# Optimization experiments

Hardware: AMD Instinct MI355X
Metric: run time of the kernel (lower is better)

## Reference

```python
import math
import jax
import jax.numpy as jnp
from jax import lax

D_MODEL = 1024
BATCH = 2
SEQ = 8192
DEPTH = 2

GRID_W = 64
CTX_LEN = 256

F32 = jnp.float32
NORM_EPS = 1e-6

DN_ALPHA = (2.0 * DEPTH) ** 0.25
DN_BETA = (8.0 * DEPTH) ** -0.25

MLA_HEADS = 8
MLA_NOPE = 64
MLA_ROPE = 32
MLA_V = 64
MLA_Q_LORA = 384
MLA_KV_LORA = 256
MLA_SCALE = (MLA_NOPE + MLA_ROPE) ** -0.5
ROPE_BASE = 10000.0
Q_BLOCK = 128

S5_WIDTH = 512
S5_GROUP = 16
S5_GROUPS = S5_WIDTH // S5_GROUP
S5_STATE = 64
S5_DT_MIN = 1e-3
S5_DT_MAX = 1e-1

EVEN_IN = MLA_Q_LORA + MLA_KV_LORA + MLA_ROPE + S5_WIDTH
EVEN_MIX = MLA_HEADS * MLA_V + S5_WIDTH

HG_HEADS = 8
HG_DK = 128
HG_DV = D_MODEL // HG_HEADS
HG_WIDTH = HG_HEADS * HG_DK
HG_VWIDTH = HG_HEADS * HG_DV
HG_IN = 3 * HG_WIDTH + 2 * HG_VWIDTH
HG_CHUNK = 64

FFN_HIDDEN = 2816
CONV_WIDTH = 3

N_EVEN = (DEPTH + 1) // 2
N_ODD = DEPTH // 2


def _layer_norm(x, g, b):
    xf = x.astype(F32)
    mu = jnp.mean(xf, -1, keepdims=True)
    var = jnp.mean(jnp.square(xf - mu), -1, keepdims=True)
    y = (xf - mu) * lax.rsqrt(var + NORM_EPS)
    return (y * g.astype(F32) + b.astype(F32)).astype(x.dtype)


def _rms_norm(x, g):
    xf = x.astype(F32)
    y = xf * lax.rsqrt(jnp.mean(jnp.square(xf), -1, keepdims=True) + NORM_EPS)
    return (y * g.astype(F32)).astype(x.dtype)


def _axial_rope_tables(length):
    rows = length // GRID_W
    row = jnp.repeat(jnp.arange(rows, dtype=F32), GRID_W)
    col = jnp.tile(jnp.arange(GRID_W, dtype=F32), rows)
    n_freq = MLA_ROPE // 4
    inv = ROPE_BASE ** (-jnp.arange(n_freq, dtype=F32) / n_freq)
    ar = row[:, None] * inv
    ac = col[:, None] * inv
    ang = jnp.concatenate([ar, ar, ac, ac], axis=-1)
    return jnp.cos(ang), jnp.sin(ang)


def _rope(x, cos, sin):
    xs = x.reshape(x.shape[:-1] + (2, 2, MLA_ROPE // 4))
    rot = jnp.stack([-xs[..., 1, :], xs[..., 0, :]], axis=-2).reshape(x.shape)
    return (x * cos + rot * sin).astype(x.dtype)


def _mla_qkv(cq, ckv, kr, q_norm, w_uq, kv_norm, w_ukv, rope):
    b, l = cq.shape[:2]
    q = (_rms_norm(cq, q_norm) @ w_uq).reshape(b, l, MLA_HEADS, MLA_NOPE + MLA_ROPE)
    kv = (_rms_norm(ckv, kv_norm) @ w_ukv).reshape(b, l, MLA_HEADS, MLA_NOPE + MLA_V)
    q_nope, q_rope = q[..., :MLA_NOPE], q[..., MLA_NOPE:]
    k_nope, v = kv[..., :MLA_NOPE], kv[..., MLA_NOPE:]
    if rope is not None:
        cos, sin = rope
        q_rope = _rope(q_rope, cos[:, None], sin[:, None])
        kr = _rope(kr, cos, sin)
    q = jnp.concatenate([q_nope, q_rope], -1)
    k = jnp.concatenate([k_nope, jnp.broadcast_to(kr[:, :, None, :], (b, l, MLA_HEADS, MLA_ROPE))], -1)
    return q, k, v


def _softmax_attend(q, k, v):
    s = jnp.einsum('bqhd,bkhd->bhqk', q, k, preferred_element_type=F32) * MLA_SCALE
    p = jax.nn.softmax(s, axis=-1).astype(v.dtype)
    return jnp.einsum('bhqk,bkhd->bqhd', p, v)


def _blocked_attend(q, k, v):
    b, l, h, d = q.shape
    qb = q.reshape(b, l // Q_BLOCK, Q_BLOCK, h, d).transpose(1, 0, 2, 3, 4)
    ob = lax.map(lambda qq: _softmax_attend(qq, k, v), qb)
    return ob.transpose(1, 0, 2, 3, 4).reshape(b, l, h, v.shape[-1])


def _s5_discretize(lam_re, lam_im, log_dt, b_re, b_im):
    lam_re, lam_im = lam_re.astype(F32), lam_im.astype(F32)
    dt = jnp.exp(log_dt.astype(F32))[:, None]
    mag = jnp.exp(lam_re * dt)
    lb_re = mag * jnp.cos(lam_im * dt)
    lb_im = mag * jnp.sin(lam_im * dt)
    den = lam_re * lam_re + lam_im * lam_im
    nr = lb_re - 1.0
    fr = (nr * lam_re + lb_im * lam_im) / den
    fi = (lb_im * lam_re - nr * lam_im) / den
    b_re, b_im = b_re.astype(F32), b_im.astype(F32)
    bb_re = fr[..., None] * b_re - fi[..., None] * b_im
    bb_im = fr[..., None] * b_im + fi[..., None] * b_re
    return lb_re, lb_im, bb_re, bb_im


def _s5_combine(e1, e2):
    a1r, a1i, b1r, b1i = e1
    a2r, a2i, b2r, b2i = e2
    return (a2r * a1r - a2i * a1i,
            a2r * a1i + a2i * a1r,
            a2r * b1r - a2i * b1i + b2r,
            a2r * b1i + a2i * b1r + b2i)


def _s5_states(u, lb_re, lb_im, bb_re, bb_im, h0):
    x_re = jnp.einsum('blgp,gnp->blgn', u, bb_re)
    x_im = jnp.einsum('blgp,gnp->blgn', u, bb_im)
    if h0 is not None:
        h_re, h_im = h0
        x_re = x_re.at[:, 0].add(lb_re * h_re - lb_im * h_im)
        x_im = x_im.at[:, 0].add(lb_re * h_im + lb_im * h_re)
    a_re = jnp.broadcast_to(lb_re, x_re.shape)
    a_im = jnp.broadcast_to(lb_im, x_im.shape)
    _, _, s_re, s_im = lax.associative_scan(_s5_combine, (a_re, a_im, x_re, x_im), axis=1)
    return s_re, s_im


def _s5_bidirectional(u, disc, c_re, c_im, h0s, need_out):
    y = None
    finals = []
    for d in range(2):
        ud = u if d == 0 else jnp.flip(u, 1)
        s_re, s_im = _s5_states(ud, *disc[d], None if h0s is None else h0s[d])
        finals.append((s_re[:, -1], s_im[:, -1]))
        if need_out:
            yd = (jnp.einsum('blgn,gpn->blgp', s_re, c_re[d].astype(F32))
                  - jnp.einsum('blgn,gpn->blgp', s_im, c_im[d].astype(F32)))
            yd = yd if d == 0 else jnp.flip(yd, 1)
            y = yd if y is None else y + yd
    return y, finals


def _even_mixer(u_ctx, u_lat, w_in, q_norm, w_uq, kv_norm, w_ukv, lam_re, lam_im, log_dt,
                b_re, b_im, c_re, c_im, d_skip, w_glu, w_out, need_ctx):
    cuts = [MLA_Q_LORA, MLA_Q_LORA + MLA_KV_LORA, MLA_Q_LORA + MLA_KV_LORA + MLA_ROPE]
    cq_c, ckv_c, kr_c, s_c = jnp.split(u_ctx @ w_in, cuts, axis=-1)
    cq_l, ckv_l, kr_l, s_l = jnp.split(u_lat @ w_in, cuts, axis=-1)
    b, l = u_lat.shape[:2]
    lc = u_ctx.shape[1]
    rope = _axial_rope_tables(l)
    q_c, k_c, v_c = _mla_qkv(cq_c, ckv_c, kr_c, q_norm, w_uq, kv_norm, w_ukv, None)
    q_l, k_l, v_l = _mla_qkv(cq_l, ckv_l, kr_l, q_norm, w_uq, kv_norm, w_ukv, rope)
    k_all = jnp.concatenate([k_c, k_l], axis=1)
    v_all = jnp.concatenate([v_c, v_l], axis=1)
    att_l = _blocked_attend(q_l, k_all, v_all).reshape(b, l, MLA_HEADS * MLA_V)
    disc = [_s5_discretize(lam_re[d], lam_im[d], log_dt[d], b_re[d], b_im[d]) for d in range(2)]
    us_c = s_c.astype(F32).reshape(b, lc, S5_GROUPS, S5_GROUP)
    us_l = s_l.astype(F32).reshape(b, l, S5_GROUPS, S5_GROUP)
    ys_c, fin_c = _s5_bidirectional(us_c, disc, c_re, c_im, None, need_ctx)
    ys_l, _ = _s5_bidirectional(us_l, disc, c_re, c_im, fin_c, True)
    d_g = d_skip.astype(F32).reshape(S5_GROUPS, S5_GROUP)

    def s5_out(y, us):
        z = (y + d_g * us).reshape(us.shape[0], us.shape[1], S5_WIDTH)
        z = jax.nn.gelu(z).astype(u_lat.dtype)
        return z * jax.nn.sigmoid(z @ w_glu)

    y_lat = jnp.concatenate([att_l, s5_out(ys_l, us_l)], -1) @ w_out
    y_ctx = None
    if need_ctx:
        att_c = _softmax_attend(q_c, k_c, v_c).reshape(b, lc, MLA_HEADS * MLA_V)
        y_ctx = jnp.concatenate([att_c, s5_out(ys_c, us_c)], -1) @ w_out
    return y_ctx, y_lat


def _hgrn_chunk_scan(q, k, v, logf, s0):
    b, l, h, _ = q.shape
    nc = l // HG_CHUNK

    def to_chunks(t):
        return t.reshape(b, nc, HG_CHUNK, h, t.shape[-1]).transpose(1, 0, 3, 2, 4)

    tri = jnp.tril(jnp.ones((HG_CHUNK, HG_CHUNK), dtype=bool))[:, :, None]

    def step(state, xs):
        qc, kc, vc, gc = xs
        cum = jnp.cumsum(gc, axis=-2)
        last = cum[..., -1:, :]
        dec = jnp.exp(jnp.where(tri, cum[..., :, None, :] - cum[..., None, :, :], -jnp.inf))
        scores = jnp.einsum('bhtk,bhsk,bhtsk->bhts', qc, kc, dec)
        o = (jnp.einsum('bhts,bhsv->bhtv', scores, vc)
             + jnp.einsum('bhtk,bhkv->bhtv', qc * jnp.exp(cum), state))
        state = (jnp.exp(last)[..., 0, :, None] * state
                 + jnp.einsum('bhsk,bhsv->bhkv', kc * jnp.exp(last - cum), vc))
        return state, o

    s_fin, o = lax.scan(step, s0, (to_chunks(q), to_chunks(k), to_chunks(v), to_chunks(logf)))
    o = o.transpose(1, 0, 3, 2, 4).reshape(b, l, h, v.shape[-1])
    return o, s_fin


def _hgrn_final_state(k, v, logf):
    tail = jnp.flip(jnp.cumsum(jnp.flip(logf, 1), axis=1), 1) - logf
    return jnp.einsum('blhk,blhv->bhkv', k * jnp.exp(tail), v)


def _odd_mixer(u_ctx, u_lat, w_in, lb, norm_g, w_out, need_ctx):
    cuts = [HG_WIDTH, 2 * HG_WIDTH, 3 * HG_WIDTH, 3 * HG_WIDTH + HG_VWIDTH]

    def prep(u):
        bb, ll = u.shape[:2]
        q, ff, fb, i, g = jnp.split(u @ w_in, cuts, axis=-1)
        heads = lambda t: t.astype(F32).reshape(bb, ll, HG_HEADS, -1)
        dirs = []
        for d, fpre in enumerate((ff, fb)):
            lbd = lb[d].reshape(HG_HEADS, HG_DK)
            f = lbd + (1.0 - lbd) * jax.nn.sigmoid(heads(fpre))
            dirs.append((1.0 - f, jnp.log(f)))
        return heads(q), heads(i), g, dirs

    q_c, v_c, g_c, dirs_c = prep(u_ctx)
    q_l, v_l, g_l, dirs_l = prep(u_lat)
    ident = lambda t: t
    flip = lambda t: jnp.flip(t, 1)
    o_c = None
    o_l = None
    for d in range(2):
        fl = ident if d == 0 else flip
        k_c, lf_c = dirs_c[d]
        k_l, lf_l = dirs_l[d]
        if need_ctx:
            s0 = jnp.zeros((u_ctx.shape[0], HG_HEADS, HG_DK, HG_DV), F32)
            oc, s_c = _hgrn_chunk_scan(fl(q_c), fl(k_c), fl(v_c), fl(lf_c), s0)
# ... rest of the reference not shown
```

## Files before the change

kernel.hip:

```cpp
#include <hip/hip_runtime.h>
#include <cstdio>
#include <cstdint>
#include <cmath>
namespace pg8 {
#define PG8_LAS __attribute__((address_space(3)))
typedef unsigned short bf16_t;
typedef short bf16x8 __attribute__((ext_vector_type(8)));
typedef float f32x4 __attribute__((ext_vector_type(4)));
typedef unsigned u32x4 __attribute__((ext_vector_type(4)));
constexpr int BM = 256, BK = 64, HALF = 128, HTB = HALF * BK * 2  , STAGE_BYTES = 8 * HTB, NXCD = 8, WGM = 8;

__host__ __device__ __forceinline__ int lds_byte(int r, int c) { const int st = (r >> 4) * 2 + (c >> 5), rr = r & 15, cc = c & 31, ob = rr * 64 + cc * 2; return st * 1024 + (ob ^ (((ob >> 9) & 1) << 5)); }
__host__ __device__ __forceinline__ void stage_rc(int b, int& R, int& C) { const int st = b / 1024, sb = b % 1024, swz = sb ^ (((sb >> 9) & 1) << 5); R = (st >> 1) * 16 + swz / 64; C = (st & 1) * 32 + (swz % 64) / 2; }
__host__ __device__ __forceinline__ int perm32(int rho) { const int n = rho >> 4, i = rho & 15; return 8 * (i >> 2) + 4 * n + (i & 3); }

struct Unit { int pm, pn; };
struct Gemm { const bf16_t* A; const bf16_t* Bt; int M, N, K, lda, ldb; };

struct StaticOrder {
    int nM, nN, nwg, G, c;
    __host__ __device__ void init(int M, int N, int G_, int c_) { nM = M / BM; nN = N / BM; nwg = nM * nN; G = G_; c = c_; }
    __host__ __device__ bool next(int i, Unit& u) const {
        const long L = (long)i * G + c; if (L >= nwg) return false;
        int wgid = (int)L; { const int q = nwg / NXCD, r = nwg % NXCD, xcd = wgid % NXCD, off = wgid / NXCD; wgid = (xcd < r ? xcd * (q + 1) : r * (q + 1) + (xcd - r) * q) + off; }
        const int nig = WGM * nN, gid = wgid / nig, fm = gid * WGM, gsz = (nM - fm) < WGM ? (nM - fm) : WGM;
        u.pm = fm + ((wgid % nig) % gsz); u.pn = (wgid % nig) / gsz; return true;
    }
    __device__ __forceinline__ void a_ready(const Unit&) const {}
    __device__ __forceinline__ void done(const Unit&) const {}
};

__device__ __forceinline__ unsigned cvt_pk_bf16(float lo, float hi) { unsigned r; asm volatile("v_cvt_pk_bf16_f32 %0, %1, %2" : "=v"(r) : "v"(lo), "v"(hi)); return r; }
template <class F> struct Epi8 {
    static constexpr bool PERM = true, AFTER_DRAIN = false; F f;
    __device__ __forceinline__ void operator()(const f32x4 (&acc)[2][2][4][2], const Unit& u, int wr, int wc, int fr, int fq) const {
        const int row0 = u.pm * BM + wr * 64 + fr, col0 = u.pn * BM + wc * 32 + 8 * fq;
#pragma unroll
        for (int ai = 0; ai < 2; ++ai)
#pragma unroll
            for (int m = 0; m < 4; ++m)
#pragma unroll
                for (int bj = 0; bj < 2; ++bj) { f(row0 + ai * HALF + m * 16, col0 + bj * HALF, acc[ai][bj][m][0], acc[ai][bj][m][1]); __builtin_amdgcn_sched_barrier(0); }
    }
};
template <class F> struct Epi4 {
    static constexpr bool PERM = false, AFTER_DRAIN = false; F f;
    __device__ __forceinline__ void operator()(const f32x4 (&acc)[2][2][4][2], const Unit& u, int wr, int wc, int fr, int fq) const {
        const int row0 = u.pm * BM + wr * 64 + fr, col0 = u.pn * BM + wc * 32 + 4 * fq;
#pragma unroll
        for (int ai = 0; ai < 2; ++ai)
#pragma unroll
            for (int m = 0; m < 4; ++m)
#pragma unroll
                for (int bj = 0; bj < 2; ++bj)
#pragma unroll
                    for (int n = 0; n < 2; ++n) { f(row0 + ai * HALF + m * 16, col0 + bj * HALF + n * 16, acc[ai][bj][m][n]); __builtin_amdgcn_sched_barrier(0); }
    }
};
template <class Epi, class Sched, bool ALIGN_EPI = false, bool SP2 = false>
__device__ __forceinline__ void gemm_phase(PG8_LAS unsigned char* lds, const Gemm g, const Sched& S, const Epi& E) {
    int tid_ = threadIdx.x; asm volatile("" : "+v"(tid_));
    const int tid = tid_, wid = __builtin_amdgcn_readfirstlane(tid >> 6), lane = tid & 63, wr = wid >> 2, wc = wid & 3, fr = lane & 15, fq = lane >> 4;
    const int K = g.K, nt = K / BK;
    unsigned voffA[2], voffB[2];
#pragma unroll
    for (int i = 0; i < 2; ++i) { int R, C; stage_rc(tid * 16 + i * 8192, R, C); const int Rb = Epi::PERM ? ((R & ~31) + perm32(R & 31)) : R;
        voffA[i] = (unsigned)(R * g.lda + C) * 2u; voffB[i] = (unsigned)(Rb * g.ldb + C) * 2u; }
    const size_t kstep = (size_t)(BK * 2);
    const size_t hstepA = (size_t)HALF * g.lda * 2, hstepB = (size_t)HALF * g.ldb * 2;
    const size_t tstepA = 2 * hstepA, tstepB = 2 * hstepB;
    const unsigned ldsw = (unsigned)wid * 1024u;
    const int aoff = lds_byte(wr * 64 + fr, fq * 8), boff = lds_byte(wc * 32 + fr, fq * 8);
#define PG8_SA(b, h) (((b) * 2 + (h)) * HTB)
#define PG8_SB(b, h) ((4 + (b) * 2 + (h)) * HTB)
#define PG8_STAGE(bufoff, gbase, voff) do { _Pragma("unroll") for (int _i = 0; _i < 2; ++_i) \
        __builtin_amdgcn_global_load_lds((const unsigned*)((const char*)(gbase) + (voff)[_i]), (PG8_LAS unsigned*)(lds + (bufoff) + ldsw + _i * 8192), 16, 0, 0); } while (0)
#define PG8_LDA(dst, b, h) do { _Pragma("unroll") for (int m = 0; m < 4; ++m) _Pragma("unroll") for (int k = 0; k < 2; ++k) dst[m][k] = *(const PG8_LAS bf16x8*)(lds + PG8_SA(b, h) + aoff + m * 2048 + k * 1024); } while (0)
#define PG8_LDB(dst, b, h) do { _Pragma("unroll") for (int n = 0; n < 2; ++n) _Pragma("unroll") for (int k = 0; k < 2; ++k) dst[n][k] = *(const PG8_LAS bf16x8*)(lds + PG8_SB(b, h) + boff + n * 2048 + k * 1024); } while (0)
#define PG8_MMA(ai, bj, At, Bt) do { __builtin_amdgcn_s_setprio(1); _Pragma("unroll") for (int m = 0; m < 4; ++m) _Pragma("unroll") for (int n = 0; n < 2; ++n) _Pragma("unroll") for (int k = 0; k < 2; ++k) \
        acc[ai][bj][m][n] = __builtin_amdgcn_mfma_f32_16x16x32_bf16(Bt[n][k], At[m][k], acc[ai][bj][m][n], 0, 0, 0); __builtin_amdgcn_s_setprio(0); } while (0)
#define PG8_WAIT_V(n) asm volatile("s_waitcnt vmcnt(" #n ")" ::: "memory")
#define PG8_WAIT_L(n) asm volatile("s_waitcnt lgkmcnt(" #n ")" ::: "memory")
#define PG8_BAR __builtin_amdgcn_s_barrier()
#define PG8_SCHED __builtin_amdgcn_sched_barrier(0)
    Unit cur, nxt; int ui = 0;
    if (!S.next(0, cur)) return;
    f32x4 acc[2][2][4][2];
#pragma unroll
    for (int a = 0; a < 2; ++a)
#pragma unroll
        for (int b = 0; b < 2; ++b)
#pragma unroll
            for (int m = 0; m < 4; ++m)
#pragma unroll
                for (int n = 0; n < 2; ++n) acc[a][b][m][n] = (f32x4){0.f, 0.f, 0.f, 0.f};
    bf16x8 At[4][2], B0[2][2], B1[2][2];
    const char* cA = (const char*)g.A + (size_t)cur.pm * tstepA; const char* cB = (const char*)g.Bt + (size_t)cur.pn * tstepB;
    S.a_ready(cur);
    if constexpr (SP2) {
        PG8_STAGE(PG8_SB(0, 0), cB, voffB); PG8_STAGE(PG8_SB(0, 1), cB + hstepB, voffB); PG8_STAGE(PG8_SA(0, 0), cA, voffA); PG8_STAGE(PG8_SA(0, 1), cA + hstepA, voffA);
        if (wr == 1) PG8_BAR;
        PG8_WAIT_V(2); PG8_BAR;
        PG8_STAGE(PG8_SB(1, 0), cB + kstep, voffB); PG8_STAGE(PG8_SA(1, 0), cA + kstep, voffA); PG8_STAGE(PG8_SB(1, 1), cB + hstepB + kstep, voffB);
        PG8_WAIT_V(6); PG8_BAR;
    } else {
        PG8_STAGE(PG8_SB(0, 0), cB, voffB); PG8_STAGE(PG8_SA(0, 0), cA, voffA); PG8_STAGE(PG8_SB(0, 1), cB + hstepB, voffB); PG8_STAGE(PG8_SA(0, 1), cA + hstepA, voffA);
        if (wr == 1) PG8_BAR;
        PG8_WAIT_V(4); PG8_BAR;
        PG8_STAGE(PG8_SB(1, 0), cB + kstep, voffB); PG8_STAGE(PG8_SA(1, 0), cA + kstep, voffA); PG8_STAGE(PG8_SB(1, 1), cB + hstepB + kstep, voffB);
// ... 176 lines not shown
}
__device__ __forceinline__ void xcd_barrier_complete(unsigned* bar, unsigned x, unsigned& nloc, unsigned& nx) {
    const unsigned G = gridDim.x * gridDim.y * gridDim.z;
    unsigned sum, cnt, mine, sp = 0u;
    for (;;) {
        sum = 0u; cnt = 0u; mine = 0u;
#pragma unroll
        for (unsigned j = 0; j < 16; ++j) { const unsigned c = xb_ld(&bar[XB_XCNT(j)]); sum += c; cnt += (c > 0u) ? 1u : 0u; mine = (j == x) ? c : mine; }
        if (sum == G) break;
        __builtin_amdgcn_s_sleep(1);
        if ((++sp & 255u) == 0u) { if (xb_ld(&bar[XB_TMO])) break; if (sp > XB_SPIN_CAP) { atomicAdd(&bar[XB_TMO], 1u); break; } }
    }
    nloc = mine > 0u ? mine : 1u; nx = cnt > 0u ? cnt : 1u;
}

__device__ __forceinline__ void xcd_barrier(const XcdBarrier& b) {
    asm volatile("s_waitcnt vmcnt(0)" ::: "memory");
    __syncthreads();
    if (threadIdx.x == 0) {
        unsigned* bar = b.bar;
        __builtin_amdgcn_s_waitcnt(0);
        unsigned nloc = b.st[0], nx = b.st[1];
        if (nloc == 0u) { xcd_barrier_complete(bar, b.x, nloc, nx); b.st[0] = nloc; b.st[1] = nx; }
        const unsigned old = xb_add(&bar[XB_XSUB(b.x)], 1u);
        const unsigned gen = old / nloc;
        if (old + 1u == (gen + 1u) * nloc) {
            __builtin_amdgcn_fence(__ATOMIC_RELEASE, "agent");
            asm volatile("s_waitcnt vmcnt(0)" ::: "memory");
            const unsigned og = xb_add(&bar[XB_TOP], 1u);
            const unsigned tg = og / nx;
            if (og + 1u == (tg + 1u) * nx) xb_add(&bar[XB_TOPGEN], 1u);
            else XB_SPIN(xb_ld(&bar[XB_TOPGEN]) == tg, bar);
            __builtin_amdgcn_fence(__ATOMIC_ACQUIRE, "agent");
            xb_add(&bar[XB_XGEN(b.x)], 1u);
            asm volatile("s_waitcnt vmcnt(0)" ::: "memory");
        } else {
            XB_SPIN(xb_ld(&bar[XB_XGEN(b.x)]) == gen, bar);
            __builtin_amdgcn_fence(__ATOMIC_ACQUIRE, "agent");
            asm volatile("s_waitcnt vmcnt(0)" ::: "memory");
        }
    }
    __syncthreads();
}


struct Frame {
    LAS unsigned char* lds;
    int tid, lane, wave, vcu, G;
};
constexpr int PTR_OFF = LDSCTL_OFF + 1024;
__device__ __forceinline__ const float* inp(const Frame& F, int i) {
    const LAS unsigned* p = (const LAS unsigned*)(F.lds + PTR_OFF) + 2 * i;
    const unsigned lo = __builtin_amdgcn_readfirstlane(p[0]), hi = __builtin_amdgcn_readfirstlane(p[1]);
    return (const float*)(((unsigned long long)hi << 32) | lo);
}
__device__ __forceinline__ unsigned char* ws_(const Frame& F) { return (unsigned char*)inp(F, 31); }
__device__ __forceinline__ float* out_(const Frame& F) { return (float*)inp(F, 32); }
__device__ __forceinline__ int modrow_of(int m) { return m < TL ? (m >> 13) : 2; }
__device__ __forceinline__ const float* xin_row(const Frame& F, int m) { return m < TL ? inp(F, 0) + (size_t)m * D : inp(F, 2) + (size_t)(m - TL) * D; }
__device__ __forceinline__ float* xres_row(const Frame& F, int m) { return m < TL ? out_(F) + (size_t)m * D : (float*)(ws_(F) + WS_XC) + (size_t)(m - TL) * D; }
__device__ __forceinline__ const float* modvec(const Frame& F, int layer, int mr, int part) { return (const float*)(ws_(F) + WS_MOD) + (size_t)(layer * 3 + mr) * 6144 + part * 1024; }

__device__ __forceinline__ void tr_item(const float* W, int ldw, int k0, int n0, bf16* dst, int dpitch, LAS float* scr, int lane) {
    { f32x4 v[8];
#pragma unroll
      for (int i = 0; i < 8; ++i) v[i] = *(const GAS f32x4*)(W + (size_t)(k0 + 8 * i + (lane >> 3)) * ldw + n0 + 4 * (lane & 7));
#pragma unroll
      for (int i = 0; i < 8; ++i) { LAS float* d = scr + (8 * i + (lane >> 3)) * 33 + 4 * (lane & 7); d[0] = v[i].x; d[1] = v[i].y; d[2] = v[i].z; d[3] = v[i].w; } }
    LDS_WAIT(); asm volatile("" ::: "memory");
    const int c = lane & 7;
#pragma unroll
    for (int j = 0; j < 4; ++j) { const int n = (lane >> 3) + 8 * j; const LAS float* s = scr + (8 * c) * 33 + n;
        v4u o; o.x = pk2(s[0 * 33], s[1 * 33]); o.y = pk2(s[2 * 33], s[3 * 33]); o.z = pk2(s[4 * 33], s[5 * 33]); o.w = pk2(s[6 * 33], s[7 * 33]);
        *(GAS v4u*)(dst + (size_t)n * dpitch + 8 * c) = o; }
    LDS_WAIT(); asm volatile("" ::: "memory");
}
__device__ __forceinline__ bool tr_plain(int& r, const float* W, int K, int N, bf16* WT, LAS float* scr, int lane) {
    const int nblk = N / 32, cnt = (K / 64) * nblk;
    if (r >= cnt) { r -= cnt; return false; }
    const int kb = r / nblk, nb = r % nblk;
    tr_item(W, N, 64 * kb, 32 * nb, WT + (size_t)(32 * nb) * K + 64 * kb, K, scr, lane); return true;
}
__device__ __forceinline__ bool tr_ffn1(int& r, const float* W, bf16* WT, LAS float* scr, int lane) {
    const int nblk = 5632 / 32, cnt = 16 * nblk;
    if (r >= cnt) { r -= cnt; return false; }
    const int kb = r / nblk, nb = r % nblk, n0 = 32 * nb, half = n0 / FFH, j = n0 % FFH, drow = (j >> 7) * 256 + half * 128 + (j & 127);
    tr_item(W, 5632, 64 * kb, n0, WT + (size_t)drow * 1024 + 64 * kb, 1024, scr, lane); return true;
}
__device__ __forceinline__ void p0_prologue(Frame& F) {
    {
        LAS float* sv = (LAS float*)(F.lds + RING_OFF);
        LAS float* red = sv + 3072;
        for (int i = F.tid; i < 3072; i += 512) { const int r = i >> 10, k = i & 1023; const float cv = (r < 2) ? inp(F, 1)[r * 1024 + k] : inp(F, 3)[k]; sv[i] = cv / (1.0f + __expf(-cv)); }
        __syncthreads();
        for (int it = blockIdx.x; it < 192; it += F.G) {
            const int layer = it / 96, cg = it % 96, col = cg * 64 + F.lane, k0 = F.wave * 128;
            const float* w = inp(F, 4) + ((size_t)layer * 1024 + k0) * 6144 + col;
            float a0 = 0.f, a1 = 0.f, a2 = 0.f;
#pragma unroll 16
            for (int k = 0; k < 128; ++k) { const float wv = w[(size_t)k * 6144]; a0 += sv[k0 + k] * wv; a1 += sv[1024 + k0 + k] * wv; a2 += sv[2048 + k0 + k] * wv; }
            red[(F.wave * 3 + 0) * 64 + F.lane] = a0; red[(F.wave * 3 + 1) * 64 + F.lane] = a1; red[(F.wave * 3 + 2) * 64 + F.lane] = a2;
            __syncthreads();
            if (F.tid < 192) { const int r = F.tid >> 6, l = F.tid & 63; float s = inp(F, 5)[layer * 6144 + cg * 64 + l];
#pragma unroll
                for (int wv = 0; wv < 8; ++wv) s += red[(wv * 3 + r) * 64 + l];
                ((float*)(ws_(F) + WS_MOD))[(size_t)(layer * 3 + r) * 6144 + cg * 64 + l] = s; }
            __syncthreads();
// ... 394 lines not shown
                if (hi == 0) wsf[r32] = alpha;
#pragma unroll
                for (int r = 0; r < 16; ++r) { const float a = wsf[crow(r, hi)]; o0[r] *= a; o1[r] *= a; }
            }
            float sum = 0.f;
#pragma unroll
            for (int kb = 0; kb < 4; ++kb)
#pragma unroll
                for (int r = 0; r < 16; ++r) { p[kb][r] = __builtin_amdgcn_exp2f(p[kb][r] - m_run); sum += p[kb][r]; }
            l_run += sum;
#pragma unroll
            for (int kb = 0; kb < 4; ++kb) {
                const bf16x8_t pa = pack_frag(p[kb], 0), pb = pack_frag(p[kb], 8);
                const LAS unsigned char* vp = Vl + (kb >> 1) * 128 + (kb & 1) * 64;
                o0 = __builtin_amdgcn_mfma_f32_32x32x16_bf16(pa, *(const LAS bf16x8_t*)(vp), o0, 0, 0, 0);
                o0 = __builtin_amdgcn_mfma_f32_32x32x16_bf16(pb, *(const LAS bf16x8_t*)(vp + 32), o0, 0, 0, 0);
                o1 = __builtin_amdgcn_mfma_f32_32x32x16_bf16(pa, *(const LAS bf16x8_t*)(vp + 32 * AT_VP), o1, 0, 0, 0);
                o1 = __builtin_amdgcn_mfma_f32_32x32x16_bf16(pb, *(const LAS bf16x8_t*)(vp + 32 * AT_VP + 32), o1, 0, 0, 0);
            }
            if (more) {
#pragma unroll
                for (int i = 0; i < 3; ++i) *(LAS v4u*)(L + AT_K0 + nxt * AT_KB + kl[i]) = na[i];
#pragma unroll
                for (int i = 0; i < 2; ++i) *(LAS v4u*)(L + AT_V0 + nxt * AT_VB + vl[i]) = nv[i]; }
            __syncthreads();
        }
        l_run += __shfl_xor(l_run, 32);
        if (hi == 0) wsf[r32] = 1.0f / l_run;
#pragma unroll
        for (int r = 0; r < 16; ++r) { const int q = crow(r, hi); const float inv = wsf[q];
            bf16* op = MIX + (size_t)(m0 + wave * 32 + q) * D + h * 64 + r32;
            op[0] = (bf16)f2bf(o0[r] * inv); op[32] = (bf16)f2bf(o1[r] * inv); }
    }
}

constexpr int HG_QT = 0, HG_KT = 17408, HG_KH = 34816, HG_VT = 53248, HG_ST = 71680, HG_DEC = 106496, HG_TOT = 107008;
constexpr int HG_NSC = 17;
constexpr size_t WS_SD = 231 * MiB;
constexpr size_t WS_DECS = WS_SD + 18 * MiB;
static_assert(WS_DECS + 32 * 17 * 128 * 4 <= WS_END, "hgrn ws");
template <bool OUT>
__device__ __forceinline__ void hgrn_pass(Frame& F, int b, int h, int dir, int sc, f32x16 (&st)[2], float& dsum) {
    LAS unsigned char* L = F.lds + RING_OFF;
    unsigned char* ws = ws_(F);
    const int tid = F.tid, lane = F.lane, r32 = lane & 31, hh = lane >> 5, wave = F.wave;
    const int k = tid & 127, tg = tid >> 7;
    const int nch = sc == 0 ? 4 : 8; const size_t rowbase = sc == 0 ? (size_t)TL + b * CTXL : (size_t)b * SEQ + (size_t)(sc - 1) * 512;
    const bf16* QF = (const bf16*)(ws + WS_QFFI);
    const float lb = ((const float*)(ws + WS_LBV))[dir * 1024 + h * 128 + k];
    const int colf = 1024 * (1 + dir) + h * 128 + k, colq = h * 128 + k, colv = 3072 + h * 128 + k;
    const int dvb = wave & 3, jb = wave >> 2;
    bf16 rq[16], rf[16], rv[16];
#define HG_LOAD(ci) do { const int cc_ = dir ? nch - 1 - (ci) : (ci); const int tl0_ = dir ? 63 - 16 * tg : 16 * tg; \
        const bf16* pf_ = QF + (rowbase + 64 * cc_ + tl0_) * 4096 + colf; const bf16* pv_ = pf_ + (colv - colf); const bf16* pq_ = pf_ + (colq - colf); const long stp_ = dir ? -4096 : 4096; \
        _Pragma("unroll") for (int jj = 0; jj < 16; ++jj) { rf[jj] = *pf_; rv[jj] = *pv_; if (OUT) rq[jj] = *pq_; pf_ += stp_; pv_ += stp_; pq_ += stp_; asm volatile("" : "+v"(pf_), "+v"(pv_), "+v"(pq_)); } } while (0)
    HG_LOAD(0);
    for (int ci = 0; ci < nch; ++ci) {
        const int cc = dir ? nch - 1 - ci : ci;
        float cum[16], kk[16];
        { float run = 0.f;
#pragma unroll
          for (int jj = 0; jj < 16; ++jj) { const float f = lb + (1.f - lb) * sigmoidf_(bf2f(rf[jj])); run += __log2f(f); cum[jj] = run; kk[jj] = 1.f - f; }
          ((LAS float*)(L + HG_TOT))[tg * 128 + k] = run; }
        __syncthreads();
        { const LAS float* tot = (const LAS float*)(L + HG_TOT) + k; const float t0 = tot[0], t1 = tot[128], t2 = tot[256], t3 = tot[384];
          const float pre = tg == 0 ? 0.f : (tg == 1 ? t0 : (tg == 2 ? t0 + t1 : t0 + t1 + t2)), total = (t0 + t1) + (t2 + t3);
          if (tg == 0) { ((LAS float*)(L + HG_DEC))[k] = __builtin_amdgcn_exp2f(total); dsum += total; }
#define HG_KH(jj) (kk[jj] * __builtin_amdgcn_exp2f(total - (pre + cum[jj])))
#define HG_PKV(a, b_) ((unsigned)rv[a] | ((unsigned)rv[b_] << 16))
          if (OUT) {
#pragma unroll
              for (int jj = 0; jj < 16; ++jj) { const float c = pre + cum[jj]; const int j = 16 * tg + jj;
                  *(LAS bf16*)(L + HG_QT + j * 272 + k * 2) = (bf16)f2bf(bf2f(rq[jj]) * __builtin_amdgcn_exp2f(c)); *(LAS bf16*)(L + HG_KT + j * 272 + k * 2) = (bf16)f2bf(kk[jj] * __builtin_amdgcn_exp2f(-c)); } }
          v4u w0, w1;
          w0.x = pk2(HG_KH(0), HG_KH(1)); w0.y = pk2(HG_KH(2), HG_KH(3)); w0.z = pk2(HG_KH(8), HG_KH(9)); w0.w = pk2(HG_KH(10), HG_KH(11));
          w1.x = pk2(HG_KH(4), HG_KH(5)); w1.y = pk2(HG_KH(6), HG_KH(7)); w1.z = pk2(HG_KH(12), HG_KH(13)); w1.w = pk2(HG_KH(14), HG_KH(15));
          *(LAS v4u*)(L + HG_KH + k * 144 + tg * 32) = w0; *(LAS v4u*)(L + HG_KH + k * 144 + tg * 32 + 16) = w1;
          w0.x = HG_PKV(0, 1); w0.y = HG_PKV(2, 3); w0.z = HG_PKV(8, 9); w0.w = HG_PKV(10, 11);
          w1.x = HG_PKV(4, 5); w1.y = HG_PKV(6, 7); w1.z = HG_PKV(12, 13); w1.w = HG_PKV(14, 15);
          *(LAS v4u*)(L + HG_VT + k * 144 + tg * 32) = w0; *(LAS v4u*)(L + HG_VT + k * 144 + tg * 32 + 16) = w1; }
#undef HG_KH
#undef HG_PKV
        if (ci + 1 < nch) HG_LOAD(ci + 1);
        __syncthreads();
        if (OUT) {
            f32x16 oacc;
#pragma unroll
            for (int r = 0; r < 16; ++r) oacc[r] = 0.f;
            const LAS unsigned char* qrow = L + HG_QT + (32 * jb + r32) * 272 + hh * 16;
            const LAS unsigned char* srow = L + HG_ST + (32 * dvb + r32) * 272 + hh * 16;
            const LAS unsigned char* vrow = L + HG_VT + (32 * dvb + r32) * 144 + hh * 16;
#pragma unroll
            for (int ks = 0; ks < 8; ++ks) oacc = __builtin_amdgcn_mfma_f32_32x32x16_bf16(*(const LAS bf16x8_t*)(qrow + ks * 32), *(const LAS bf16x8_t*)(srow + ks * 32), oacc, 0, 0, 0);
            {
                f32x16 at;
#pragma unroll
                for (int r = 0; r < 16; ++r) at[r] = 0.f;
                const LAS unsigned char* krow = L + HG_KT + r32 * 272 + hh * 16;
#pragma unroll
                for (int ks = 0; ks < 8; ++ks) at = __builtin_amdgcn_mfma_f32_32x32x16_bf16(*(const LAS bf16x8_t*)(krow + ks * 32), *(const LAS bf16x8_t*)(qrow + ks * 32), at, 0, 0, 0);
                if (jb == 0) {
#pragma unroll
                    for (int r = 0; r < 16; ++r) if (crow(r, hh) > r32) at[r] = 0.f; }
                oacc = __builtin_amdgcn_mfma_f32_32x32x16_bf16(pack_frag(at, 0), *(const LAS bf16x8_t*)(vrow + 0), oacc, 0, 0, 0);
                oacc = __builtin_amdgcn_mfma_f32_32x32x16_bf16(pack_frag(at, 8), *(const LAS bf16x8_t*)(vrow + 32), oacc, 0, 0, 0);
            }
            if (jb == 1) {
// ... 96 lines not shown
    __device__ __forceinline__ void operator()(int row, int col, f32x4 v0, f32x4 v1) const {
        v4u w; w.x = pg8::cvt_pk_bf16(v0[0], v0[1]); w.y = pg8::cvt_pk_bf16(v0[2], v0[3]); w.z = pg8::cvt_pk_bf16(v1[0], v1[1]); w.w = pg8::cvt_pk_bf16(v1[2], v1[3]);
        if (col < 672) *(GAS v4u*)(cqkv + (size_t)row * CQKV_LD + col) = w;
        else if (col < EVEN_IN) { const int c = col - 672; *(GAS v4u*)(ug + ((size_t)(c >> 4) * TT + row) * 16 + (c & 15)) = w; }
    }
};
struct FBf16 {
    bf16* o; int ld;
    __device__ __forceinline__ void operator()(int row, int col, f32x4 v0, f32x4 v1) const {
        v4u w; w.x = pg8::cvt_pk_bf16(v0[0], v0[1]); w.y = pg8::cvt_pk_bf16(v0[2], v0[3]); w.z = pg8::cvt_pk_bf16(v1[0], v1[1]); w.w = pg8::cvt_pk_bf16(v1[2], v1[3]);
        *(GAS v4u*)(o + (size_t)row * ld + col) = w;
    }
};
struct FGlu {
    const bf16* z; bf16* mix;
    __device__ __forceinline__ void operator()(int row, int col, f32x4 v0, f32x4 v1) const {
        float zz[8]; unpack8(*(const GAS v4u*)(z + (size_t)row * 512 + col), zz);
        float o[8];
#pragma unroll
        for (int j = 0; j < 4; ++j) { o[j] = zz[j] * sigmoidf_(v0[j]); o[4 + j] = zz[4 + j] * sigmoidf_(v1[j]); }
        *(GAS v4u*)(mix + (size_t)row * D + 512 + col) = pack8(o);
    }
};
struct FQ {
    bf16* qb; const float* rope;
    __device__ __forceinline__ void operator()(int row, int col, f32x4 v0, f32x4 v1) const {
        float x[8] = {v0[0], v0[1], v0[2], v0[3], v1[0], v1[1], v1[2], v1[3]}, p[8];
#pragma unroll
        for (int j = 0; j < 8; ++j) p[j] = __shfl_xor(x[j], 16);
        const bool isctx = row >= TL; const int b = isctx ? ((row - TL) >> 8) : (row >> 13), t = isctx ? ((row - TL) & 255) : (row & 8191), tq = isctx ? SEQ + t : t;
        const int h = col / 96, d = col - h * 96;
        if (d >= 64 && !isctx) { const int idx = d - 64, a = idx >> 4, half = (idx >> 3) & 1, pos = a ? (t & 63) : (t >> 6);
#pragma unroll
            for (int f = 0; f < 8; ++f) { const float cs = rope[2 * (pos * 8 + f)], sn = rope[2 * (pos * 8 + f) + 1]; x[f] = half ? x[f] * cs + p[f] * sn : x[f] * cs - p[f] * sn; } }
#pragma unroll
        for (int j = 0; j < 8; ++j) x[j] *= QSCALE;
        *(GAS v4u*)(qb + ((size_t)(b * 8 + h) * TQK + tq) * 96 + d) = pack8(x);
        asm volatile("" ::: "memory");
    }
};
struct FKV {
    bf16* kb; bf16* vb;
    __device__ __forceinline__ void operator()(int row, int col, f32x4 v0, f32x4 v1) const {
        v4u w; w.x = pg8::cvt_pk_bf16(v0[0], v0[1]); w.y = pg8::cvt_pk_bf16(v0[2], v0[3]); w.z = pg8::cvt_pk_bf16(v1[0], v1[1]); w.w = pg8::cvt_pk_bf16(v1[2], v1[3]);
        const bool isctx = row >= TL; const int b = isctx ? ((row - TL) >> 8) : (row >> 13), t = isctx ? ((row - TL) & 255) : (row & 8191), tk = isctx ? t : CTXL + t;
        const int h = col >> 7, e = col & 127;
        if (e < 64) *(GAS v4u*)(kb + ((size_t)(b * 8 + h) * TQK + tk) * 96 + e) = w;
        else { const int kk = tk & 63, pos = (kk & 48) | (kk & 3) | ((kk & 4) << 1) | ((kk & 8) >> 1);
            bf16* p = vb + (((size_t)(b * 8 + h) * (TQK / 64) + (tk >> 6)) * 64 + (e - 64)) * 64 + pos;
            p[0] = (bf16)(w.x & 0xffffu); p[64] = (bf16)(w.x >> 16); p[128] = (bf16)(w.y & 0xffffu); p[192] = (bf16)(w.y >> 16);
            p[256] = (bf16)(w.z & 0xffffu); p[320] = (bf16)(w.z >> 16); p[384] = (bf16)(w.w & 0xffffu); p[448] = (bf16)(w.w >> 16); }
    }
};
struct FResid {
    float* xl; float* xc; const float* gate;
    int first; int row_off;
    __device__ __forceinline__ void operator()(int row_, int col, f32x4 v) const {
        const int row = row_ + row_off;
        const f32x4 gv = *(const GAS f32x4*)(gate + (size_t)modrow_of(row) * 6144 + col);
        if (row < TL) { float* xp = xl + (size_t)row * D + col; const f32x4 xo = *(const GAS f32x4*)xp; *(GAS f32x4*)xp = (first ? xo * DN_ALPHA : xo) + gv * v; }
        else { float* xp = xc + (size_t)(row - TL) * D + col; *(GAS f32x4*)xp = *(const GAS f32x4*)xp + gv * v; }
    }
};
struct FHgIn {
    bf16* qffi; bf16* g;
    __device__ __forceinline__ void operator()(int row, int col, f32x4 v0, f32x4 v1) const {
        v4u w; w.x = pg8::cvt_pk_bf16(v0[0], v0[1]); w.y = pg8::cvt_pk_bf16(v0[2], v0[3]); w.z = pg8::cvt_pk_bf16(v1[0], v1[1]); w.w = pg8::cvt_pk_bf16(v1[2], v1[3]);
        if (col < 4096) *(GAS v4u*)(qffi + (size_t)row * 4096 + col) = w; else *(GAS v4u*)(g + (size_t)row * D + (col - 4096)) = w;
    }
};
struct EpiConvGate {
    static constexpr bool PERM = true, AFTER_DRAIN = false;
    bf16* hg; bf16* ab; bf16* gb; const float* cw; const float* cb;
    __device__ __forceinline__ void operator()(const pg8::f32x4 (&acc)[2][2][4][2], const pg8::Unit& u, int wr, int wc, int fr, int fq) const {
        const int hc0 = 128 * u.pn + 32 * wc + 8 * fq;
#pragma unroll
        for (int ai = 0; ai < 2; ++ai) {
            const int rowbase = u.pm * 256 + 128 * ai + 64 * wr, g64 = rowbase >> 6;
#pragma unroll
            for (int n = 0; n < 2; ++n) {
                const int hc = hc0 + 4 * n;
                const f32x4 w0 = *(const GAS f32x4*)(cw + hc), w1 = *(const GAS f32x4*)(cw + FFH + hc), w2 = *(const GAS f32x4*)(cw + 2 * FFH + hc), b0 = *(const GAS f32x4*)(cb + hc);
                float out[4][4];
#pragma unroll
                for (int e = 0; e < 4; ++e) { float a[4], up[4], dn[4], l15[4], l0[4];
#pragma unroll
                    for (int m = 0; m < 4; ++m) { a[m] = acc[ai][0][m][n][e]; up[m] = __shfl_up(a[m], 1, 16); dn[m] = __shfl_down(a[m], 1, 16); l15[m] = __shfl(a[m], 15, 16); l0[m] = __shfl(a[m], 0, 16); }
#pragma unroll
                    for (int m = 0; m < 4; ++m) { const float prev = fr > 0 ? up[m] : (m > 0 ? l15[m > 0 ? m - 1 : 0] : 0.f), next = fr < 15 ? dn[m] : (m < 3 ? l0[m < 3 ? m + 1 : 3] : 0.f);
                        const float cv = b0[e] + w0[e] * prev + w1[e] * a[m] + w2[e] * next; out[m][e] = siluf_(cv) * acc[ai][1][m][n][e]; } }
#pragma unroll
                for (int m = 0; m < 4; ++m) { const int r64 = 16 * m + fr, row = rowbase + r64;
                    if (r64 != 0 && r64 != 63) { v2u w; w.x = pk2(out[m][0], out[m][1]); w.y = pk2(out[m][2], out[m][3]); *(GAS v2u*)(hg + (size_t)row * FFH + hc) = w; }
                    if (r64 <= 1 || r64 >= 62) { const int slot = r64 <= 1 ? r64 : r64 - 60; const f32x4 ra = acc[ai][0][m][n];
                        v2u w; w.x = pk2(ra[0], ra[1]); w.y = pk2(ra[2], ra[3]); *(GAS v2u*)(ab + (size_t)(g64 * 4 + slot) * FFH + hc) = w;
                        if (r64 == 0 || r64 == 63) { const f32x4 rg = acc[ai][1][m][n]; v2u wg; wg.x = pk2(rg[0], rg[1]); wg.y = pk2(rg[2], rg[3]); *(GAS v2u*)(gb + (size_t)(g64 * 2 + (r64 == 63 ? 1 : 0)) * FFH + hc) = wg; } }
                }
                __builtin_amdgcn_sched_barrier(0);
            }
        }
    }
};
template <class E> __device__ __forceinline__ void run_gemm_off(Frame& F, const bf16* A, int lda, const bf16* Bt, int ldb, int M, int N, int K, const E& e, int boff) {
    pg8::Gemm g{A, Bt, M, N, K, lda, ldb}; pg8::StaticOrder S; S.init(M, N, F.G, (int)((blockIdx.x + F.G - boff) % F.G));
    pg8::gemm_phase<E, pg8::StaticOrder, true, true>(F.lds + RING_OFF, g, S, e);
}
template <class E> __device__ __forceinline__ void run_gemm(Frame& F, const bf16* A, int lda, const bf16* Bt, int ldb, int M, int N, int K, const E& e) {
    pg8::Gemm g{A, Bt, M, N, K, lda, ldb}; pg8::StaticOrder S; S.init(M, N, F.G, (int)blockIdx.x);
    pg8::gemm_phase<E, pg8::StaticOrder, true, true>(F.lds + RING_OFF, g, S, e);
}

constexpr int NPH = 26;
struct Args { const float* in[31]; float* out; unsigned char* ws; int ph_lo, ph_hi; };
__global__ void __launch_bounds__(NWAVES * 64, 2) mk_fwd(Args args) {
    extern __shared__ __attribute__((aligned(16))) unsigned char lds[];
    Frame F;
    F.lds = (LAS unsigned char*)lds;
    F.tid = threadIdx.x; F.lane = F.tid & 63; F.wave = __builtin_amdgcn_readfirstlane(F.tid >> 6);
    F.G = gridDim.x; { const int bx = blockIdx.x; F.vcu = (F.G % 8 == 0) ? (bx % 8) * (F.G / 8) + bx / 8 : bx; }
    for (int u = F.tid; u < (LDS_BYTES - LDSCTL_OFF) / 4; u += NWAVES * 64) ((LAS unsigned*)(F.lds + LDSCTL_OFF))[u] = 0u;
    __syncthreads();
    if (F.tid == 0) {
#pragma unroll
        for (int i = 0; i < 31; ++i) ((LAS unsigned long long*)(F.lds + PTR_OFF))[i] = (unsigned long long)args.in[i];
        ((LAS unsigned long long*)(F.lds + PTR_OFF))[31] = (unsigned long long)args.ws; ((LAS unsigned long long*)(F.lds + PTR_OFF))[32] = (unsigned long long)args.out;
    }
    __syncthreads();
    const int lo = args.ph_lo, hi = args.ph_hi;
    const bool multi = (hi - lo) > 1;
    if (multi) (void)xcd_barrier_post((unsigned*)ws_(F) + CW_BAR, (volatile LAS unsigned*)(F.lds + MISC_OFF) + 8);
#ifndef ONLY_PHASE
#define ONLY_PHASE -1
#endif
#define WSP ws_(F)
#define MODP ((const float*)(ws_(F) + WS_MOD))
#define ABUF ((bf16*)(ws_(F) + WS_A))
#ifndef SKIP_PHASE
#define SKIP_PHASE -1
#endif
#define IN(k) ((ONLY_PHASE < 0 || ONLY_PHASE == (k)) && SKIP_PHASE != (k) && lo <= (k) && (k) < hi)
#define SEAM(k) do { if (IN(k) && IN((k) + 1)) { XcdBarrier bar_; bar_.bar = (unsigned*)ws_(F) + CW_BAR; bar_.x = xb_xcc_id(); bar_.st = (volatile LAS unsigned*)(F.lds + MISC_OFF) + 8; xcd_barrier(bar_); } asm volatile("" : "+v"(F.tid), "+v"(F.lane)); } while (0)
    int pk = 0;
#ifndef REPEAT_PHASE
#define REPEAT_PHASE -1
#endif
#define PHASE(...) do { if (IN(pk)) { __VA_ARGS__ } if (REPEAT_PHASE == pk && IN(pk)) { { XcdBarrier bar_; bar_.bar = (unsigned*)ws_(F) + CW_BAR; bar_.x = xb_xcc_id(); bar_.st = (volatile LAS unsigned*)(F.lds + MISC_OFF) + 8; xcd_barrier(bar_); } asm volatile("" : "+v"(F.tid), "+v"(F.lane)); { __VA_ARGS__ } } SEAM(pk); ++pk; } while (0)
    PHASE( p0_prologue(F); p0_s5_tables(F); );
    PHASE( ph_init_rows(F); );
    PHASE( pg8::Epi8<FInProj> e{{(bf16*)(WSP + WS_CQKV), (bf16*)(WSP + WS_UG)}}; run_gemm(F, ABUF, D, (const bf16*)(WSP + WS_WIN0), D, TT, EVEN_IN_PAD, D, e); );
    PHASE( ph_s5_finals(F); );
    PHASE( ph_s5_carry(F); );
    PHASE( ph_mla_norm(F); );
    PHASE(
        { pg8::Epi8<FQ> e{{(bf16*)(WSP + WS_QB), (const float*)(WSP + WS_ROPE)}}; run_gemm(F, (const bf16*)(WSP + WS_CQKV), CQKV_LD, (const bf16*)(WSP + WS_WUQ), 384, TT, 768, 384, e); }
        { pg8::Epi8<FKV> e{{(bf16*)(WSP + WS_KB), (bf16*)(WSP + WS_VB)}}; run_gemm(F, (const bf16*)(WSP + WS_CQKV) + 384, CQKV_LD, (const bf16*)(WSP + WS_WUKV), 256, TT, 1024, 256, e); }
    );
    PHASE( ph_s5_out(F); );
    PHASE( ph_attn(F); );
    PHASE( pg8::Epi8<FGlu> e{{(const bf16*)(WSP + WS_Z), (bf16*)(WSP + WS_MIX)}}; run_gemm(F, (const bf16*)(WSP + WS_Z), 512, (const bf16*)(WSP + WS_WGLU), 512, TT, 512, 512, e); );
    PHASE( pg8::Epi4<FResid> e{{out_(F), (float*)(WSP + WS_XC), MODP + 0 * 3 * 6144 + 2 * 1024, 1, 0}}; run_gemm(F, (const bf16*)(WSP + WS_MIX), D, (const bf16*)(WSP + WS_WOUT0), D, TT, D, D, e); );
    PHASE( ph_layernorm(F, TT, 0, 0, 0, 3, nullptr, 0); );
    PHASE( EpiConvGate e{(bf16*)(WSP + WS_HG), (bf16*)(WSP + WS_AB), (bf16*)(WSP + WS_GB), inp(F, 9), inp(F, 10)}; run_gemm(F, ABUF, D, (const bf16*)(WSP + WS_F1T0), D, TT, 2 * FFH, D, e); );
    PHASE( ph_convfix(F, TT, 0); );
    PHASE( pg8::Epi4<FResid> e{{out_(F), (float*)(WSP + WS_XC), MODP + 0 * 3 * 6144 + 5 * 1024, 1, 0}}; run_gemm(F, (const bf16*)(WSP + WS_HG), FFH, (const bf16*)(WSP + WS_F2T0), FFH, TT, D, FFH, e); );
    PHASE( ph_layernorm(F, TT, 0, 1, 1, 0, nullptr, 0); );
    PHASE( pg8::Epi8<FHgIn> e{{(bf16*)(WSP + WS_QFFI), (bf16*)(WSP + WS_G)}}; run_gemm(F, ABUF, D, (const bf16*)(WSP + WS_HGINT), D, TT, 5120, D, e); );
    PHASE( ph_hgrn_states(F); );
    PHASE( ph_hgrn_out(F); );
    PHASE( ph_hg_gate(F); );
    PHASE( pg8::Epi4<FResid> e{{out_(F), (float*)(WSP + WS_XC), MODP + 1 * 3 * 6144 + 2 * 1024, 1, 0}}; run_gemm(F, (const bf16*)(WSP + WS_O), D, (const bf16*)(WSP + WS_HGOUTT), D, TL, D, D, e); );
    PHASE( ph_layernorm(F, TL, 1, 0, 1, 3); );
    PHASE( EpiConvGate e{(bf16*)(WSP + WS_HG), (bf16*)(WSP + WS_AB), (bf16*)(WSP + WS_GB), inp(F, 9) + (size_t)3 * FFH, inp(F, 10) + FFH}; run_gemm(F, ABUF, D, (const bf16*)(WSP + WS_F1T1), D, TL, 2 * FFH, D, e); );
    PHASE( ph_convfix(F, TL, 1); );
    PHASE( pg8::Epi4<FResid> e{{out_(F), (float*)(WSP + WS_XC), MODP + 1 * 3 * 6144 + 5 * 1024, 1, 0}}; run_gemm(F, (const bf16*)(WSP + WS_HG), FFH, (const bf16*)(WSP + WS_F2T1), FFH, TL, D, FFH, e); );
    PHASE( ph_layernorm(F, TL, 1, 1, -1, 0); );
#undef PHASE
#undef IN
#undef SEAM
}

extern "C" void kernel_launch(void* const* d_in, const int* in_sizes, int n_in, void* d_out, int out_size, void* d_ws, size_t ws_size, hipStream_t stream) {
    static int grid = 0;
    if (grid == 0) {
        if (n_in != 31 || out_size != TL * D || ws_size < WS_END) { fprintf(stderr, "kernel_launch: unexpected shapes n_in %d out %d ws %zu\n", n_in, out_size, ws_size); grid = -1; return; }
        int dev = 0, cus = 0;
        if (hipGetDevice(&dev) != hipSuccess || hipDeviceGetAttribute(&cus, hipDeviceAttributeMultiprocessorCount, dev) != hipSuccess) { grid = -1; return; }
        if (hipFuncSetAttribute((const void*)mk_fwd, hipFuncAttributeMaxDynamicSharedMemorySize, LDS_BYTES) != hipSuccess) { fprintf(stderr, "kernel_launch: hipFuncSetAttribute failed\n"); grid = -1; return; }
        int per_cu = 0;
        if (hipOccupancyMaxActiveBlocksPerMultiprocessor(&per_cu, (const void*)mk_fwd, NWAVES * 64, LDS_BYTES) != hipSuccess || per_cu < 1) fprintf(stderr, "kernel_launch: occupancy query says %d\n", per_cu);
        (void)hipGetLastError();
        grid = cus;
    }
    if (grid < 0) return;
    if (hipMemsetAsync((char*)d_ws + WS_CTL, 0, CTL_ZERO_BYTES, stream) != hipSuccess) return;
    Args a{};
    for (int i = 0; i < 31; ++i) a.in[i] = (const float*)d_in[i];
    a.out = (float*)d_out; a.ws = (unsigned char*)d_ws;
#ifndef MK_ONE_LAUNCH
#define MK_ONE_LAUNCH 1
#endif
    if (MK_ONE_LAUNCH) { a.ph_lo = 0; a.ph_hi = NPH; hipLaunchKernelGGL(mk_fwd, dim3(grid), dim3(NWAVES * 64), LDS_BYTES, stream, a); }
    else for (int p = 0; p < NPH; ++p) { a.ph_lo = p; a.ph_hi = p + 1; hipLaunchKernelGGL(mk_fwd, dim3(grid), dim3(NWAVES * 64), LDS_BYTES, stream, a); }
}
```

Measured before the change: 2.379 ms.

## Batch residual GEMM epilogue loads and drop per-fragment scheduling barriers

Replaces the per-fragment residual functor with a dedicated epilogue that loads the gate vectors once per tile and batches all residual reads for a half-tile before the writes, so many global loads are in flight at once. It removes sched_barrier fences from the generic 8/4-wide epilogues so the compiler can interleave their stores. It also tags more pointers as global address space so the compiler emits global instead of flat memory ops. Debug macros DUPQ/DUPKV are added that can repeat the Q/KV GEMMs for timing; they default to one run. The batched loads raise register pressure in the epilogue.

```diff
diff --git a/kernel.hip b/kernel.hip
--- a/kernel.hip
+++ b/kernel.hip
@@ -40,7 +40,7 @@
 #pragma unroll
             for (int m = 0; m < 4; ++m)
 #pragma unroll
-                for (int bj = 0; bj < 2; ++bj) { f(row0 + ai * HALF + m * 16, col0 + bj * HALF, acc[ai][bj][m][0], acc[ai][bj][m][1]); __builtin_amdgcn_sched_barrier(0); }
+                for (int bj = 0; bj < 2; ++bj) { f(row0 + ai * HALF + m * 16, col0 + bj * HALF, acc[ai][bj][m][0], acc[ai][bj][m][1]); }
     }
 };
 template <class F> struct Epi4 {
@@ -54,7 +54,7 @@
 #pragma unroll
                 for (int bj = 0; bj < 2; ++bj)
 #pragma unroll
-                    for (int n = 0; n < 2; ++n) { f(row0 + ai * HALF + m * 16, col0 + bj * HALF + n * 16, acc[ai][bj][m][n]); __builtin_amdgcn_sched_barrier(0); }
+                    for (int n = 0; n < 2; ++n) { f(row0 + ai * HALF + m * 16, col0 + bj * HALF + n * 16, acc[ai][bj][m][n]); }
     }
 };
 template <class Epi, class Sched, bool ALIGN_EPI = false, bool SP2 = false>
@@ -337,7 +337,7 @@
 __device__ __forceinline__ const float* inp(const Frame& F, int i) {
     const LAS unsigned* p = (const LAS unsigned*)(F.lds + PTR_OFF) + 2 * i;
     const unsigned lo = __builtin_amdgcn_readfirstlane(p[0]), hi = __builtin_amdgcn_readfirstlane(p[1]);
-    return (const float*)(((unsigned long long)hi << 32) | lo);
+    return (const float*)(const GAS float*)(((unsigned long long)hi << 32) | lo);
 }
 __device__ __forceinline__ unsigned char* ws_(const Frame& F) { return (unsigned char*)inp(F, 31); }
 __device__ __forceinline__ float* out_(const Frame& F) { return (float*)inp(F, 32); }
@@ -838,7 +838,7 @@
     const int dvb = wave & 3, jb = wave >> 2;
     bf16 rq[16], rf[16], rv[16];
 #define HG_LOAD(ci) do { const int cc_ = dir ? nch - 1 - (ci) : (ci); const int tl0_ = dir ? 63 - 16 * tg : 16 * tg; \
-        const bf16* pf_ = QF + (rowbase + 64 * cc_ + tl0_) * 4096 + colf; const bf16* pv_ = pf_ + (colv - colf); const bf16* pq_ = pf_ + (colq - colf); const long stp_ = dir ? -4096 : 4096; \
+        const GAS bf16* pf_ = (const GAS bf16*)(QF + (rowbase + 64 * cc_ + tl0_) * 4096 + colf); const GAS bf16* pv_ = pf_ + (colv - colf); const GAS bf16* pq_ = pf_ + (colq - colf); const long stp_ = dir ? -4096 : 4096; \
         _Pragma("unroll") for (int jj = 0; jj < 16; ++jj) { rf[jj] = *pf_; rv[jj] = *pv_; if (OUT) rq[jj] = *pq_; pf_ += stp_; pv_ += stp_; pq_ += stp_; asm volatile("" : "+v"(pf_), "+v"(pv_), "+v"(pq_)); } } while (0)
     HG_LOAD(0);
     for (int ci = 0; ci < nch; ++ci) {
@@ -1041,14 +1041,37 @@
             p[256] = (bf16)(w.z & 0xffffu); p[320] = (bf16)(w.z >> 16); p[384] = (bf16)(w.w & 0xffffu); p[448] = (bf16)(w.w >> 16); }
     }
 };
-struct FResid {
-    float* xl; float* xc; const float* gate;
-    int first; int row_off;
-    __device__ __forceinline__ void operator()(int row_, int col, f32x4 v) const {
-        const int row = row_ + row_off;
-        const f32x4 gv = *(const GAS f32x4*)(gate + (size_t)modrow_of(row) * 6144 + col);
-        if (row < TL) { float* xp = xl + (size_t)row * D + col; const f32x4 xo = *(const GAS f32x4*)xp; *(GAS f32x4*)xp = (first ? xo * DN_ALPHA : xo) + gv * v; }
-        else { float* xp = xc + (size_t)(row - TL) * D + col; *(GAS f32x4*)xp = *(const GAS f32x4*)xp + gv * v; }
+struct EpiResid {
+    static constexpr bool PERM = false, AFTER_DRAIN = false;
+    float* xl; float* xc; const float* gate; int first; int row_off;
+    __device__ __forceinline__ void operator()(const pg8::f32x4 (&acc)[2][2][4][2], const pg8::Unit& u, int wr, int wc, int fr, int fq) const {
+        const int trow = u.pm * 256 + row_off, col0 = u.pn * 256 + wc * 32 + 4 * fq;
+        const bool lat = trow < TL;
+        GAS float* xb = (GAS float*)(lat ? xl + (size_t)trow * D : xc + (size_t)(trow - TL) * D) + (size_t)(wr * 64 + fr) * D + col0;
+        const GAS float* gp = (const GAS float*)gate + (size_t)modrow_of(trow) * 6144 + col0;
+        f32x4 gv[2][2];
+#pragma unroll
+        for (int bj = 0; bj < 2; ++bj)
+#pragma unroll
+            for (int n = 0; n < 2; ++n) gv[bj][n] = *(const GAS f32x4*)(gp + bj * 128 + n * 16);
+        const float a0 = (first && lat) ? DN_ALPHA : 1.0f;
+#pragma unroll
+        for (int ai = 0; ai < 2; ++ai) {
+            f32x4 xo[4][2][2];
+#pragma unroll
+            for (int m = 0; m < 4; ++m)
+#pragma unroll
+                for (int bj = 0; bj < 2; ++bj)
+#pragma unroll
+                    for (int n = 0; n < 2; ++n) xo[m][bj][n] = *(const GAS f32x4*)(xb + (size_t)(ai * 128 + m * 16) * D + bj * 128 + n * 16);
+#pragma unroll
+            for (int m = 0; m < 4; ++m)
+#pragma unroll
+                for (int bj = 0; bj < 2; ++bj)
+#pragma unroll
+                    for (int n = 0; n < 2; ++n) *(GAS f32x4*)(xb + (size_t)(ai * 128 + m * 16) * D + bj * 128 + n * 16) = xo[m][bj][n] * a0 + gv[bj][n] * acc[ai][bj][m][n];
+            __builtin_amdgcn_sched_barrier(0);
+        }
     }
 };
 struct FHgIn {
@@ -1141,27 +1164,33 @@
     PHASE( ph_s5_carry(F); );
     PHASE( ph_mla_norm(F); );
     PHASE(
-        { pg8::Epi8<FQ> e{{(bf16*)(WSP + WS_QB), (const float*)(WSP + WS_ROPE)}}; run_gemm(F, (const bf16*)(WSP + WS_CQKV), CQKV_LD, (const bf16*)(WSP + WS_WUQ), 384, TT, 768, 384, e); }
-        { pg8::Epi8<FKV> e{{(bf16*)(WSP + WS_KB), (bf16*)(WSP + WS_VB)}}; run_gemm(F, (const bf16*)(WSP + WS_CQKV) + 384, CQKV_LD, (const bf16*)(WSP + WS_WUKV), 256, TT, 1024, 256, e); }
+#ifndef DUPQ
+#define DUPQ 1
+#endif
+#ifndef DUPKV
+#define DUPKV 1
+#endif
+        _Pragma("unroll") for (int rep = 0; rep < DUPQ; ++rep) { pg8::Epi8<FQ> e{{(bf16*)(WSP + WS_QB), (const float*)(WSP + WS_ROPE)}}; run_gemm(F, (const bf16*)(WSP + WS_CQKV), CQKV_LD, (const bf16*)(WSP + WS_WUQ), 384, TT, 768, 384, e); }
+        _Pragma("unroll") for (int rep = 0; rep < DUPKV; ++rep) { pg8::Epi8<FKV> e{{(bf16*)(WSP + WS_KB), (bf16*)(WSP + WS_VB)}}; run_gemm(F, (const bf16*)(WSP + WS_CQKV) + 384, CQKV_LD, (const bf16*)(WSP + WS_WUKV), 256, TT, 1024, 256, e); }
     );
     PHASE( ph_s5_out(F); );
     PHASE( ph_attn(F); );
     PHASE( pg8::Epi8<FGlu> e{{(const bf16*)(WSP + WS_Z), (bf16*)(WSP + WS_MIX)}}; run_gemm(F, (const bf16*)(WSP + WS_Z), 512, (const bf16*)(WSP + WS_WGLU), 512, TT, 512, 512, e); );
-    PHASE( pg8::Epi4<FResid> e{{out_(F), (float*)(WSP + WS_XC), MODP + 0 * 3 * 6144 + 2 * 1024, 1, 0}}; run_gemm(F, (const bf16*)(WSP + WS_MIX), D, (const bf16*)(WSP + WS_WOUT0), D, TT, D, D, e); );
+    PHASE( EpiResid e{out_(F), (float*)(WSP + WS_XC), MODP + 0 * 3 * 6144 + 2 * 1024, 1, 0}; run_gemm(F, (const bf16*)(WSP + WS_MIX), D, (const bf16*)(WSP + WS_WOUT0), D, TT, D, D, e); );
     PHASE( ph_layernorm(F, TT, 0, 0, 0, 3, nullptr, 0); );
     PHASE( EpiConvGate e{(bf16*)(WSP + WS_HG), (bf16*)(WSP + WS_AB), (bf16*)(WSP + WS_GB), inp(F, 9), inp(F, 10)}; run_gemm(F, ABUF, D, (const bf16*)(WSP + WS_F1T0), D, TT, 2 * FFH, D, e); );
     PHASE( ph_convfix(F, TT, 0); );
-    PHASE( pg8::Epi4<FResid> e{{out_(F), (float*)(WSP + WS_XC), MODP + 0 * 3 * 6144 + 5 * 1024, 1, 0}}; run_gemm(F, (const bf16*)(WSP + WS_HG), FFH, (const bf16*)(WSP + WS_F2T0), FFH, TT, D, FFH, e); );
+    PHASE( EpiResid e{out_(F), (float*)(WSP + WS_XC), MODP + 0 * 3 * 6144 + 5 * 1024, 1, 0}; run_gemm(F, (const bf16*)(WSP + WS_HG), FFH, (const bf16*)(WSP + WS_F2T0), FFH, TT, D, FFH, e); );
     PHASE( ph_layernorm(F, TT, 0, 1, 1, 0, nullptr, 0); );
     PHASE( pg8::Epi8<FHgIn> e{{(bf16*)(WSP + WS_QFFI), (bf16*)(WSP + WS_G)}}; run_gemm(F, ABUF, D, (const bf16*)(WSP + WS_HGINT), D, TT, 5120, D, e); );
     PHASE( ph_hgrn_states(F); );
     PHASE( ph_hgrn_out(F); );
     PHASE( ph_hg_gate(F); );
-    PHASE( pg8::Epi4<FResid> e{{out_(F), (float*)(WSP + WS_XC), MODP + 1 * 3 * 6144 + 2 * 1024, 1, 0}}; run_gemm(F, (const bf16*)(WSP + WS_O), D, (const bf16*)(WSP + WS_HGOUTT), D, TL, D, D, e); );
+    PHASE( EpiResid e{out_(F), (float*)(WSP + WS_XC), MODP + 1 * 3 * 6144 + 2 * 1024, 1, 0}; run_gemm(F, (const bf16*)(WSP + WS_O), D, (const bf16*)(WSP + WS_HGOUTT), D, TL, D, D, e); );
     PHASE( ph_layernorm(F, TL, 1, 0, 1, 3); );
     PHASE( EpiConvGate e{(bf16*)(WSP + WS_HG), (bf16*)(WSP + WS_AB), (bf16*)(WSP + WS_GB), inp(F, 9) + (size_t)3 * FFH, inp(F, 10) + FFH}; run_gemm(F, ABUF, D, (const bf16*)(WSP + WS_F1T1), D, TL, 2 * FFH, D, e); );
     PHASE( ph_convfix(F, TL, 1); );
-    PHASE( pg8::Epi4<FResid> e{{out_(F), (float*)(WSP + WS_XC), MODP + 1 * 3 * 6144 + 5 * 1024, 1, 0}}; run_gemm(F, (const bf16*)(WSP + WS_HG), FFH, (const bf16*)(WSP + WS_F2T1), FFH, TL, D, FFH, e); );
+    PHASE( EpiResid e{out_(F), (float*)(WSP + WS_XC), MODP + 1 * 3 * 6144 + 5 * 1024, 1, 0}; run_gemm(F, (const bf16*)(WSP + WS_HG), FFH, (const bf16*)(WSP + WS_F2T1), FFH, TL, D, FFH, e); );
     PHASE( ph_layernorm(F, TL, 1, 1, -1, 0); );
 #undef PHASE
 #undef IN
```

Result: faster. 2.309 ms (-2.9%).
